# Performance work log

Hardware: AMD Instinct MI355X
Metric: run time of the kernel (lower is better)

The kernel has to match this reference:

```python
import math
import jax, jax.numpy as jnp
from jax import lax

D_MODEL = 1024
BATCH = 16
SEQ = 2048
DEPTH = 2

CTX_LEN = 256
GRID_W = 64
Q_BLOCK = 128
ROPE_THETA = 10000.0
EPS = 1e-6
HEAD_DIM = 64
N_BRANCH = 4
BRANCH_WIDTH = 4 * HEAD_DIM
MLA_HEADS = 4
MLA_Q_LORA = 192
MLA_KV_LORA = 128
MLA_NOPE = 64
MLA_ROPE = 32
MLA_V = 64
MLA_QK = MLA_NOPE + MLA_ROPE
NA_HEADS = 4
NA_ROWS = 8
NA_COLS = 16
DIFF_HEADS = 4
DIFF_DIM = 32
GQA_HEADS = 4
GQA_KV_HEADS = 2
D_FF = 4 * D_MODEL
SPLIT_SIZES = (MLA_Q_LORA, MLA_KV_LORA, MLA_ROPE,
               3 * NA_HEADS * HEAD_DIM,
               3 * DIFF_HEADS * 2 * DIFF_DIM,
               (GQA_HEADS + 2 * GQA_KV_HEADS) * HEAD_DIM,
               N_BRANCH * D_MODEL)
IN_COLS = sum(SPLIT_SIZES)


def rmsnorm(x, g):
    xf = x.astype(jnp.float32)
    y = xf * lax.rsqrt(jnp.mean(xf * xf, axis=-1, keepdims=True) + EPS)
    return (y * g.astype(jnp.float32)).astype(x.dtype)


def modulate(h, shift, scale):
    return h * (1.0 + scale) + shift


def split_last(z, sizes):
    parts, start = [], 0
    for n in sizes:
        parts.append(z[..., start:start + n])
        start += n
    return parts


def flat_heads(o):
    return o.reshape(*o.shape[:2], -1)


def rope_tables(rows, cols, rot_dim):
    n = rot_dim // 4
    inv_freq = jnp.power(ROPE_THETA, -jnp.arange(n, dtype=jnp.float32) / n)
    ang_r = rows.astype(jnp.float32)[:, None] * inv_freq
    ang_c = cols.astype(jnp.float32)[:, None] * inv_freq
    ang = jnp.concatenate([ang_r, ang_r, ang_c, ang_c], axis=-1)
    return jnp.cos(ang), jnp.sin(ang)


def apply_rope(t, cos, sin):
    shape = (cos.shape[0],) + (1,) * (t.ndim - 3) + (cos.shape[-1],)
    cos, sin = cos.reshape(shape), sin.reshape(shape)
    t1, t2, t3, t4 = jnp.split(t, 4, axis=-1)
    rot = jnp.concatenate([-t2, t1, -t4, t3], axis=-1)
    return (t * cos + rot * sin).astype(t.dtype)


def sweep_query_blocks(fn, q):
    B, S = q.shape[:2]
    nb = S // Q_BLOCK
    qb = jnp.moveaxis(q.reshape(B, nb, Q_BLOCK, *q.shape[2:]), 1, 0)
    out = lax.map(fn, qb)
    return jnp.moveaxis(out, 0, 1).reshape(B, S, *out.shape[3:])


def gqa_attention(q, k, v):
    B, _, H, d = q.shape
    n_kv = k.shape[2]
    G = H // n_kv
    scale = d ** -0.5

    def block(qb):
        qb = qb.reshape(B, Q_BLOCK, n_kv, G, d)
        s = jnp.einsum('bqngd,bknd->bngqk', qb, k).astype(jnp.float32) * scale
        p = jax.nn.softmax(s, axis=-1).astype(v.dtype)
        o = jnp.einsum('bngqk,bknd->bqngd', p, v)
        return o.reshape(B, Q_BLOCK, H, v.shape[-1])

    return sweep_query_blocks(block, q)


def mla_mixer(zl, zc, rope, g_qa, w_uq, g_kva, w_ukv, g_q, g_k, need_ctx):
    cos, sin = rope

    def queries(cq):
        q = (rmsnorm(cq, g_qa) @ w_uq).reshape(*cq.shape[:2], MLA_HEADS, MLA_QK)
        return rmsnorm(q, g_q)

    def keys_values(ckv, k_rope):
        kv = (rmsnorm(ckv, g_kva) @ w_ukv).reshape(*ckv.shape[:2], MLA_HEADS, MLA_NOPE + MLA_V)
        k_rope = jnp.broadcast_to(k_rope[:, :, None, :], (*k_rope.shape[:2], MLA_HEADS, MLA_ROPE))
        k = jnp.concatenate([kv[..., :MLA_NOPE], k_rope], axis=-1)
        return rmsnorm(k, g_k), kv[..., MLA_NOPE:]

    def rotate(t):
        return jnp.concatenate([t[..., :MLA_NOPE], apply_rope(t[..., MLA_NOPE:], cos, sin)], axis=-1)

    cq, ckv, kr = zl
    cq_c, ckv_c, kr_c = zc
    ql = rotate(queries(cq))
    kl, vl = keys_values(ckv, kr)
    kl = rotate(kl)
    k_ctx, v_ctx = keys_values(ckv_c, kr_c)
    o = gqa_attention(ql, jnp.concatenate([kl, k_ctx], axis=1), jnp.concatenate([vl, v_ctx], axis=1))
    o_c = flat_heads(gqa_attention(queries(cq_c), k_ctx, v_ctx)) if need_ctx else None
    return flat_heads(o), o_c


def na_mixer(zl, zc, g_q, g_k, rpb, need_ctx):
    def qkv(z):
        z = z.reshape(*z.shape[:2], 3, NA_HEADS, HEAD_DIM)
        return rmsnorm(z[:, :, 0], g_q), rmsnorm(z[:, :, 1], g_k), z[:, :, 2]

    ql, kl, vl = qkv(zl)
    qc, k_ctx, v_ctx = qkv(zc)
    B, S = ql.shape[:2]
    n_rows = S // GRID_W
    win_r = min(NA_ROWS, n_rows)
    win_c = NA_COLS
    n_nb = win_r * win_c
    scale = HEAD_DIM ** -0.5

    def to_grid(t):
        return t.reshape(B, n_rows, GRID_W, NA_HEADS, HEAD_DIM)

    k_grid, v_grid = to_grid(kl), to_grid(vl)
    row_start = jnp.clip(jnp.arange(n_rows) - win_r // 2, 0, n_rows - win_r)
    col = jnp.arange(GRID_W)
    col_idx = jnp.clip(col - win_c // 2, 0, GRID_W - win_c)[:, None] + jnp.arange(win_c)
    dc = col_idx - col[:, None] + (NA_COLS - 1)

    def row_block(args):
        q_row, r = args
        r0 = row_start[r]
        k_nb = jnp.take(lax.dynamic_slice_in_dim(k_grid, r0, win_r, axis=1), col_idx, axis=2)
        v_nb = jnp.take(lax.dynamic_slice_in_dim(v_grid, r0, win_r, axis=1), col_idx, axis=2)
        dr = r0 + jnp.arange(win_r) - r + (NA_ROWS - 1)
        bias = rpb[:, dr[:, None, None], dc[None, :, :]].transpose(0, 2, 1, 3)
        s_nb = jnp.einsum('bqhd,brqchd->bhqrc', q_row, k_nb).astype(jnp.float32) * scale + bias.astype(jnp.float32)
        s_ctx = jnp.einsum('bqhd,bkhd->bhqk', q_row, k_ctx).astype(jnp.float32) * scale
        p = jax.nn.softmax(jnp.concatenate([s_nb.reshape(B, NA_HEADS, GRID_W, n_nb), s_ctx], axis=-1), axis=-1)
        p = p.astype(v_nb.dtype)
        p_nb = p[..., :n_nb].reshape(B, NA_HEADS, GRID_W, win_r, win_c)
        return (jnp.einsum('bhqrc,brqchd->bqhd', p_nb, v_nb)
                + jnp.einsum('bhqk,bkhd->bqhd', p[..., n_nb:], v_ctx))

    out = lax.map(row_block, (jnp.moveaxis(to_grid(ql), 1, 0), jnp.arange(n_rows)))
    o = jnp.moveaxis(out, 0, 1).reshape(B, S, NA_HEADS * HEAD_DIM)
    o_c = flat_heads(gqa_attention(qc, k_ctx, v_ctx)) if need_ctx else None
    return o, o_c


def diff_mixer(zl, zc, rope, g_q, g_k, lq1, lk1, lq2, lk2, g_sub, lam_init, need_ctx):
    cos, sin = rope
    width = DIFF_HEADS * 2 * DIFF_DIM

    def qk(z, which, g):
        t = z[..., which * width:(which + 1) * width].reshape(*z.shape[:2], DIFF_HEADS, 2, DIFF_DIM)
        return rmsnorm(t, g)

    def vals(z):
        return z[..., 2 * width:].reshape(*z.shape[:2], DIFF_HEADS, 2 * DIFF_DIM)

    lam = (jnp.exp(jnp.sum(lq1.astype(jnp.float32) * lk1.astype(jnp.float32)))
           - jnp.exp(jnp.sum(lq2.astype(jnp.float32) * lk2.astype(jnp.float32))) + lam_init)
    scale = DIFF_DIM ** -0.5

    def attend(q, k, v):
        def block(qb):
            s = jnp.einsum('bqhmd,bkhmd->bhmqk', qb, k).astype(jnp.float32) * scale
            p = jax.nn.softmax(s, axis=-1)
            p_diff = (p[:, :, 0] - lam * p[:, :, 1]).astype(v.dtype)
            return jnp.einsum('bhqk,bkhd->bqhd', p_diff, v)
        o = rmsnorm(sweep_query_blocks(block, q), g_sub) * (1.0 - lam_init)
        return flat_heads(o)

    ql = apply_rope(qk(zl, 0, g_q), cos, sin)
    kl = apply_rope(qk(zl, 1, g_k), cos, sin)
    vl = vals(zl)
    k_ctx, v_ctx = qk(zc, 1, g_k), vals(zc)
    o = attend(ql, jnp.concatenate([kl, k_ctx], axis=1), jnp.concatenate([vl, v_ctx], axis=1))
    o_c = attend(qk(zc, 0, g_q), k_ctx, v_ctx) if need_ctx else None
    return o, o_c


def gqa_mixer(zl, zc, rope, g_q, g_k, need_ctx):
    cos, sin = rope
    nq, nkv = GQA_HEADS * HEAD_DIM, GQA_KV_HEADS * HEAD_DIM

    def qkv(z):
        q = rmsnorm(z[..., :nq].reshape(*z.shape[:2], GQA_HEADS, HEAD_DIM), g_q)
        k = rmsnorm(z[..., nq:nq + nkv].reshape(*z.shape[:2], GQA_KV_HEADS, HEAD_DIM), g_k)
        v = z[..., nq + nkv:].reshape(*z.shape[:2], GQA_KV_HEADS, HEAD_DIM)
        return q, k, v

    ql, kl, vl = qkv(zl)
    qc, k_ctx, v_ctx = qkv(zc)
    ql, kl = apply_rope(ql, cos, sin), apply_rope(kl, cos, sin)
    o = gqa_attention(ql, jnp.concatenate([kl, k_ctx], axis=1), jnp.concatenate([vl, v_ctx], axis=1))
    o_c = flat_heads(gqa_attention(qc, k_ctx, v_ctx)) if need_ctx else None
    return flat_heads(o), o_c


def merge_branches(branches, z_gate, w_branch, w_out):
    o = jnp.stack(branches, axis=2)
    proj = jnp.einsum('bsnw,nwd->bsnd', o, w_branch)
    gate = jax.nn.sigmoid(z_gate.reshape(*z_gate.shape[:2], N_BRANCH, D_MODEL))
    return jnp.sum(gate * proj, axis=2) @ w_out


def sq_relu_mlp(h, w_up, w_down):
    return jnp.square(jax.nn.relu(h @ w_up)) @ w_down


def setup_inputs(seed: int = 0) -> dict:
    key = jax.random.key(seed)
    k = jax.random.split(key, 31)
    L, D = DEPTH, D_MODEL

    def nrm(i, shape, scale):
        return scale * jax.random.normal(k[i], shape, jnp.float32)

    def gain(i, shape):
        return 1.0 + nrm(i, shape, 0.1)

    return {
        'x': nrm(0, (BATCH, SEQ, D), 1.0),
        'c': nrm(1, (BATCH, D), 1.0),
        'ctx': nrm(2, (BATCH, CTX_LEN, D), 1.0),
        'c_ctx': nrm(3, (D,), 1.0),
        'w_ada': nrm(4, (L, D, 6 * D), 0.5 * D ** -0.5),
        'b_ada': nrm(5, (L, 6 * D), 0.02),
        'g_norm1': gain(6, (L, D)),
        'g_norm2': gain(7, (L, D)),
        'w_in': nrm(8, (L, D, IN_COLS), D ** -0.5),
        'g_mla_qa': gain(9, (L, MLA_Q_LORA)),
        'w_mla_uq': nrm(10, (L, MLA_Q_LORA, MLA_HEADS * MLA_QK), MLA_Q_LORA ** -0.5),
        'g_mla_kva': gain(11, (L, MLA_KV_LORA)),
        'w_mla_ukv': nrm(12, (L, MLA_KV_LORA, MLA_HEADS * (MLA_NOPE + MLA_V)), MLA_KV_LORA ** -0.5),
        'g_mla_q': gain(13, (L, MLA_QK)),
        'g_mla_k': gain(14, (L, MLA_QK)),
        'g_na_q': gain(15, (L, HEAD_DIM)),
        'g_na_k': gain(16, (L, HEAD_DIM)),
        'na_rpb': nrm(17, (L, NA_HEADS, 2 * NA_ROWS - 1, 2 * NA_COLS - 1), 0.02),
        'g_diff_q': gain(18, (L, DIFF_DIM)),
        'g_diff_k': gain(19, (L, DIFF_DIM)),
        'diff_lq1': nrm(20, (L, DIFF_DIM), 0.1),
        'diff_lk1': nrm(21, (L, DIFF_DIM), 0.1),
        'diff_lq2': nrm(22, (L, DIFF_DIM), 0.1),
        'diff_lk2': nrm(23, (L, DIFF_DIM), 0.1),
        'g_diff_sub': gain(24, (L, 2 * DIFF_DIM)),
        'g_gqa_q': gain(25, (L, HEAD_DIM)),
        'g_gqa_k': gain(26, (L, HEAD_DIM)),
        'w_branch': nrm(27, (L, N_BRANCH, BRANCH_WIDTH, D), BRANCH_WIDTH ** -0.5),
        'w_out': nrm(28, (L, D, D), D ** -0.5),
        'w_up': nrm(29, (L, D, D_FF), D ** -0.5),
# ... rest of the reference not shown
```

## Files before the change

### kernel.hip

```cpp
#include <hip/hip_runtime.h>
#include <hip/hip_cooperative_groups.h>
#include <cstdio>
namespace cg = cooperative_groups;

typedef _Float16 half_t;
typedef __attribute__((ext_vector_type(8))) _Float16 h8;
typedef __attribute__((ext_vector_type(4))) _Float16 h4;
typedef __attribute__((ext_vector_type(4))) float f4;
typedef __attribute__((ext_vector_type(16))) float f16v;

#define DI __device__ __forceinline__
#define LAS __attribute__((address_space(3)))

constexpr int NB = 16, SEQ = 2048, CTX = 256, TOK = 2304, NTOK = NB * TOK;
constexpr float LOG2E = 1.4426950408889634f;
constexpr float EPS = 1e-6f;

constexpr int NQK = 2048;
constexpr int NVT = 768;
constexpr int ZS = 576;
constexpr size_t W_QK = 0;
constexpr size_t W_V = W_QK + (size_t)NQK * 1024;
constexpr size_t W_GATE = W_V + (size_t)NVT * 1024;
constexpr size_t W_BR = W_GATE + (size_t)4096 * 1024;
// ... 104 lines not shown
  }
  nloc = mine > 0u ? mine : 1u; nx = cnt > 0u ? cnt : 1u;
}
DI void xcd_barrier(char* ws_, LAS unsigned char* lds_, int wv_) {
  asm volatile("s_waitcnt vmcnt(0)" ::: "memory");
  __syncthreads();
  if (tid_opaque(wv_) == 0) {
    char* wsl = ws_;
    asm volatile("" : "+s"(wsl));
    unsigned* bar = (unsigned*)(wsl + OFF_BAR);
    volatile LAS unsigned* st = (volatile LAS unsigned*)(lds_ + GEMM_LDS);
    const unsigned x = xb_xcc_id();
    __builtin_amdgcn_s_waitcnt(0);
    unsigned nloc = st[0], nx = st[1];
    if (nloc == 0u) { xcd_barrier_complete(bar, x, nloc, nx); st[0] = nloc; st[1] = nx; }
    const unsigned old = xb_add(&bar[XB_XSUB(x)], 1u);
    const unsigned gen = old / nloc;
    if (old + 1u == (gen + 1u) * nloc) {
      __builtin_amdgcn_fence(__ATOMIC_RELEASE, "agent");
      asm volatile("s_waitcnt vmcnt(0)" ::: "memory");
      const unsigned og = xb_add(&bar[XB_TOP], 1u);
      const unsigned tg = og / nx;
      if (og + 1u == (tg + 1u) * nx) xb_add(&bar[XB_TOPGEN], 1u);
      else XB_SPIN(xb_ld(&bar[XB_TOPGEN]) == tg, bar);
      __builtin_amdgcn_fence(__ATOMIC_ACQUIRE, "agent");
      xb_add(&bar[XB_XGEN(x)], 1u);
      asm volatile("s_waitcnt vmcnt(0)" ::: "memory");
    } else {
      XB_SPIN(xb_ld(&bar[XB_XGEN(x)]) == gen, bar);
      __builtin_amdgcn_fence(__ATOMIC_ACQUIRE, "agent");
      asm volatile("s_waitcnt vmcnt(0)" ::: "memory");
    }
  }
  __syncthreads();
}

DI void phase_mods(float* mods, char* smem, int wv_) {
  const KPtr p = kp();
  float* sil = (float*)smem;
  const int tid = tid_opaque(wv_);
  for (int w = blockIdx.x; w < 192; w += gridDim.x) {
    const int l = w / 96, n0 = (w % 96) * 64;
    __syncthreads();
    for (int idx = tid; idx < 17 * 1024; idx += NTHR) {
      const int b = idx >> 10, k = idx & 1023;
      const float v = (b < 16) ? p->c[b * 1024 + k] : p->c_ctx[k];
      sil[idx] = v / (1.f + expf(-v));
    }
    __syncthreads();
    const int kq = tid >> 6, nn = tid & 63;
    float acc[17];
#pragma unroll
    for (int b = 0; b < 17; ++b) acc[b] = 0.f;
    const float* wp = p->w_ada + (size_t)l * 1024 * 6144 + (size_t)(kq * 128) * 6144 + n0 + nn;
    const float* sp = sil + kq * 128;
#pragma unroll 4
    for (int k = 0; k < 128; ++k) {
      const float wv = wp[(size_t)k * 6144];
#pragma unroll
      for (int b = 0; b < 17; ++b) acc[b] += sp[b * 1024 + k] * wv;
    }
    __syncthreads();
    float* red = (float*)smem;
#pragma unroll
    for (int b = 0; b < 17; ++b) red[(kq * 17 + b) * 64 + nn] = acc[b];
    __syncthreads();
    for (int idx = tid; idx < 17 * 64; idx += NTHR) {
      float s = p->b_ada[l * 6144 + n0 + (idx & 63)];
#pragma unroll
      for (int q = 0; q < 8; ++q) s += red[q * 17 * 64 + idx];
      mods[((size_t)l * 17 + (idx >> 6)) * 6144 + n0 + (idx & 63)] = s;
    }
  }
  __syncthreads();
}

DI void tconv_job(const float* src, int ld, int c0, int K, int Kvalid, int Nvalid, int Npad, half_t* dst, int& base,
                  float* tile, int wv_) {
  const int nnt = Npad / 64, tot = (K / 64) * nnt;
  const int G = gridDim.x;
  const int start = (int)((blockIdx.x + G - (base % G)) % G);
  const int tid_ = tid_opaque(wv_);
  const int tx = tid_ & 63, ty = tid_ >> 6;
  for (int t = start; t < tot; t += G) {
    const int kt = t / nnt, nt = t % nnt;
    __syncthreads();
#pragma unroll 4
    for (int i = 0; i < 8; ++i) {
      const int k = i * 8 + ty, n = nt * 64 + tx;
      tile[k * 65 + tx] = (n < Nvalid && kt * 64 + k < Kvalid) ? src[(size_t)(kt * 64 + k) * ld + c0 + n] : 0.f;
    }
    __syncthreads();
#pragma unroll 4
    for (int i = 0; i < 8; ++i) {
      const int n = i * 8 + ty;
      dst[(size_t)(nt * 64 + n) * K + kt * 64 + tx] = (half_t)tile[tx * 65 + n];
    }
  }
  base += tot;
}

DI void phase_norm(const float* xl, const float* xc, const float* gam, const float* mods_l, int sh_off,
                   int sc_off, half_t* h, bool skip_ctx, const float* part, float* xc_store, int wv_) {
  const int tid_ = tid_opaque(wv_);
  const int wave = tid_ >> 6, lane = tid_ & 63;
  for (int g = blockIdx.x * NWAVE + wave; g < NTOK; g += gridDim.x * NWAVE) {
    const int b = g / TOK, t = g - b * TOK;
    const bool isctx = t >= SEQ;
    if (isctx && skip_ctx) continue;
    const float* src = isctx ? xc + ((size_t)b * CTX + (t - SEQ)) * 1024 : xl + ((size_t)b * SEQ + t) * 1024;
    const float* mod = mods_l + (size_t)(isctx ? 16 : b) * 6144;
    float4 v[4];
    float ss = 0.f;
#pragma unroll
    for (int i = 0; i < 4; ++i) {
      v[i] = *(const float4*)(src + i * 256 + lane * 4);
      ss += v[i].x * v[i].x + v[i].y * v[i].y + v[i].z * v[i].z + v[i].w * v[i].w;
    }
    if (isctx && part != nullptr) {
      const size_t ro = ((size_t)b * CTX + (t - SEQ)) * 1024;
      ss = 0.f;
#pragma unroll
      for (int i = 0; i < 4; ++i) {
#pragma unroll
        for (int ks = 0; ks < 4; ++ks) {
          const float4 pv = *(const float4*)(part + (size_t)ks * NB * CTX * 1024 + ro + i * 256 + lane * 4);
          v[i].x += pv.x; v[i].y += pv.y; v[i].z += pv.z; v[i].w += pv.w;
        }
        ss += v[i].x * v[i].x + v[i].y * v[i].y + v[i].z * v[i].z + v[i].w * v[i].w;
        if (xc_store != nullptr) *(float4*)(xc_store + ro + i * 256 + lane * 4) = v[i];
      }
    }
    ss = wave_sum(ss);
    const float rstd = rsqrtf(ss * (1.f / 1024.f) + EPS);
#pragma unroll
    for (int i = 0; i < 4; ++i) {
      const int col = i * 256 + lane * 4;
      const float4 gg = *(const float4*)(gam + col);
      const float4 sc = *(const float4*)(mod + sc_off + col);
      const float4 sh = *(const float4*)(mod + sh_off + col);
      h4 o;
      o[0] = (half_t)(v[i].x * rstd * gg.x * (1.f + sc.x) + sh.x);
      o[1] = (half_t)(v[i].y * rstd * gg.y * (1.f + sc.y) + sh.y);
      o[2] = (half_t)(v[i].z * rstd * gg.z * (1.f + sc.z) + sh.z);
      o[3] = (half_t)(v[i].w * rstd * gg.w * (1.f + sc.w) + sh.w);
      *(h4*)(h + (size_t)g * 1024 + col) = o;
    }
  }
}

constexpr int BK = 64, HALF = 128, HTB = HALF * BK * 2;
DI int lds_byte(int r, int c) { const int st = (r >> 4) * 2 + (c >> 5), rr = r & 15, cc = c & 31, ob = rr * 64 + cc * 2; return st * 1024 + (ob ^ (((ob >> 9) & 1) << 5)); }
DI void stage_rc(int b, int& R, int& C) { const int st = b / 1024, sb = b % 1024, swz = sb ^ (((sb >> 9) & 1) << 5); R = (st >> 1) * 16 + swz / 64; C = (st & 1) * 32 + (swz % 64) / 2; }
DI int perm32(int rho) { const int n = rho >> 4, i = rho & 15; return 8 * (i >> 2) + 4 * n + (i & 3); }

struct GUnit { const char* A; const char* B; int nt, pm, pn, aux, ks; };

DI bool tile_map(int L, int nM, int nN, int& pm, int& pn) {
  const int nwg = nM * nN;
  if (L >= nwg) return false;
  int wgid = L;
  { const int q = nwg / 8, r = nwg % 8, xcd = wgid % 8, off = wgid / 8; wgid = (xcd < r ? xcd * (q + 1) : r * (q + 1) + (xcd - r) * q) + off; }
  const int nig = 8 * nN, gid = wgid / nig, fm = gid * 8, gsz = (nM - fm) < 8 ? (nM - fm) : 8;
  pm = fm + ((wgid % nig) % gsz); pn = (wgid % nig) / gsz;
  return true;
}

template <bool PERM, class Sched, class Epi>
DI void gemm256(LAS unsigned char* lds, const Sched& S, const Epi& E, int wv_) {
  const int tid = tid_opaque(wv_), wid = __builtin_amdgcn_readfirstlane(tid >> 6), lane = tid & 63, wr = wid >> 2, wc = wid & 3, fr = lane & 15, fq = lane >> 4;
  unsigned cvA0, cvA1, cvB0, cvB1;
  { int R, C;
    stage_rc(tid * 16, R, C); cvA0 = (unsigned)R * S.lda2 + C * 2; cvB0 = (unsigned)(PERM ? ((R & ~31) + perm32(R & 31)) : R) * S.ldb2 + C * 2;
    stage_rc(tid * 16 + 8192, R, C); cvA1 = (unsigned)R * S.lda2 + C * 2; cvB1 = (unsigned)(PERM ? ((R & ~31) + perm32(R & 31)) : R) * S.ldb2 + C * 2; }
  const size_t chA = (size_t)HALF * S.lda2, chB = (size_t)HALF * S.ldb2;
  const size_t kstep = (size_t)(BK * 2);
  const unsigned ldsw = (unsigned)wid * 1024u;
  const int aoff = lds_byte(wr * 64 + fr, fq * 8), boff = lds_byte(wc * 32 + fr, fq * 8);
#define G_SA(b, h) (((b) * 2 + (h)) * HTB)
#define G_SB(b, h) ((4 + (b) * 2 + (h)) * HTB)
#define G_STAGE(bufoff, gbase, v0, v1) do { \
    __builtin_amdgcn_global_load_lds((const unsigned*)((const char*)(gbase) + (v0)), (LAS unsigned*)(lds + (bufoff) + ldsw), 16, 0, 0); \
    __builtin_amdgcn_global_load_lds((const unsigned*)((const char*)(gbase) + (v1)), (LAS unsigned*)(lds + (bufoff) + ldsw + 8192), 16, 0, 0); } while (0)
#define G_LDA(dst, b, h) do { _Pragma("unroll") for (int m = 0; m < 4; ++m) _Pragma("unroll") for (int k = 0; k < 2; ++k) dst[m][k] = *(const LAS h8*)(lds + G_SA(b, h) + aoff + m * 2048 + k * 1024); } while (0)
#define G_LDB(dst, b, h) do { _Pragma("unroll") for (int n = 0; n < 2; ++n) _Pragma("unroll") for (int k = 0; k < 2; ++k) dst[n][k] = *(const LAS h8*)(lds + G_SB(b, h) + boff + n * 2048 + k * 1024); } while (0)
#define G_MMA(ai, bj, At, Bt) do { __builtin_amdgcn_s_setprio(1); _Pragma("unroll") for (int m = 0; m < 4; ++m) _Pragma("unroll") for (int n = 0; n < 2; ++n) _Pragma("unroll") for (int k = 0; k < 2; ++k) \
    acc[ai][bj][m][n] = __builtin_amdgcn_mfma_f32_16x16x32_f16(Bt[n][k], At[m][k], acc[ai][bj][m][n], 0, 0, 0); __builtin_amdgcn_s_setprio(0); } while (0)
#define G_WAIT_V(n) asm volatile("s_waitcnt vmcnt(" #n ")" ::: "memory")
#define G_WAIT_L(n) asm volatile("s_waitcnt lgkmcnt(" #n ")" ::: "memory")
#define G_BAR __builtin_amdgcn_s_barrier()
#define G_SCHED __builtin_amdgcn_sched_barrier(0)
  GUnit cur, nxt;
  int ui = 0;
  if (!S.next(0, cur)) return;
  f4 acc[2][2][4][2];
#pragma unroll
  for (int a = 0; a < 2; ++a)
#pragma unroll
    for (int b = 0; b < 2; ++b)
#pragma unroll
      for (int m = 0; m < 4; ++m)
#pragma unroll
        for (int n = 0; n < 2; ++n) acc[a][b][m][n] = f4{0.f, 0.f, 0.f, 0.f};
  h8 At[4][2], B0[2][2], B1[2][2];
  const char* cA = cur.A;
  const char* cB = cur.B;
  G_STAGE(G_SB(0, 0), cB, cvB0, cvB1); G_STAGE(G_SA(0, 0), cA, cvA0, cvA1); G_STAGE(G_SB(0, 1), cB + chB, cvB0, cvB1); G_STAGE(G_SA(0, 1), cA + chA, cvA0, cvA1);
  if (wr == 1) G_BAR;
  G_WAIT_V(4); G_BAR;
  G_STAGE(G_SB(1, 0), cB + kstep, cvB0, cvB1); G_STAGE(G_SA(1, 0), cA + kstep, cvA0, cvA1); G_STAGE(G_SB(1, 1), cB + chB + kstep, cvB0, cvB1);
  G_WAIT_V(6); G_BAR;
  for (;;) {
    const bool has_next = S.next(ui + 1, nxt);
    const char* nA = has_next ? nxt.A : cA;
    const char* nB = has_next ? nxt.B : cB;
    int nt = cur.nt;
    asm volatile("" : "+s"(nt));
    for (int t = 0; t < nt; t += 2) {
      const bool last = (t == nt - 2);
      const char* a1 = cA + (size_t)(t + 1) * kstep;
      const char* a2 = last ? nA : cA + (size_t)(t + 2) * kstep;
      const char* b2 = last ? nB : cB + (size_t)(t + 2) * kstep;
      const char* a3 = a2 + kstep;
      const char* b3 = b2 + kstep;
      G_LDB(B0, 0, 0); G_SCHED; G_LDA(At, 0, 0); G_STAGE(G_SA(1, 1), a1 + chA, cvA0, cvA1);
      G_WAIT_L(8); G_BAR; G_WAIT_L(0); G_MMA(0, 0, At, B0); G_BAR; G_SCHED;
      G_LDB(B1, 0, 1); G_STAGE(G_SB(0, 0), b2, cvB0, cvB1);
      G_BAR; G_WAIT_L(0); G_MMA(0, 1, At, B1); G_BAR;
      G_LDA(At, 0, 1); G_STAGE(G_SA(0, 0), a2, cvA0, cvA1);
      G_BAR; G_WAIT_L(0); G_MMA(1, 0, At, B0); G_BAR; G_SCHED;
// ... 193 lines not shown
    }
    const int L2 = L - nfull;
    if (L2 >= nctx * nN * 4) return false;
    const int ks = L2 & 3, t = L2 >> 2;
    u.pm = t / nN; u.pn = t - u.pm * nN;
    const int kq = K >> 2;
    u.A = (const char*)(A + (size_t)row0_of(u.pm, 2) * K + ks * kq); u.B = (const char*)(B + (size_t)u.pn * 256 * K + ks * kq);
    u.nt = kq >> 6; u.aux = 1; u.ks = ks;
    return true;
  }
};
struct EpiResid {
  const float* xl_src; float* xl_dst; float* part; const float* mods_l; int gt_off;
  DI void operator()(const f4 (&acc)[2][2][4][2], const GUnit& u, int wr, int wc, int fr, int fq) const {
    const bool isctx = u.aux == 1;
    const int g0 = row0_of(u.pm, isctx ? 2 : 1), b = g0 / TOK, t0 = g0 - b * TOK;
    const int col0 = u.pn * 256 + wc * 32;
    const size_t rowoff = (size_t)(wr * 64) * 1024 + col0;
    const char* src = (const char*)(xl_src + ((size_t)b * SEQ + (isctx ? 0 : t0)) * 1024 + rowoff);
    char* dst = (char*)(xl_dst + ((size_t)b * SEQ + (isctx ? 0 : t0)) * 1024 + rowoff);
    const char* gt = (const char*)(mods_l + (size_t)(isctx ? 16 : b) * 6144 + gt_off + col0);
    const unsigned lo = (unsigned)(fr * 1024 + 4 * fq) * 4u, glo = (unsigned)(4 * fq) * 4u;
    f4 gv[2][2];
#pragma unroll
    for (int bj = 0; bj < 2; ++bj)
#pragma unroll
      for (int n = 0; n < 2; ++n) gv[bj][n] = *(const f4*)(gt + (bj * 128 + n * 16) * 4 + glo);
    if (!isctx) {
#pragma unroll
      for (int ai = 0; ai < 2; ++ai)
#pragma unroll
        for (int mh = 0; mh < 2; ++mh) {
          f4 xv[2][2][2];
#pragma unroll
          for (int mm = 0; mm < 2; ++mm)
#pragma unroll
            for (int bj = 0; bj < 2; ++bj)
#pragma unroll
              for (int n = 0; n < 2; ++n)
                xv[mm][bj][n] = *(const f4*)(src + ((size_t)(ai * 128 + (mh * 2 + mm) * 16) * 1024 + bj * 128 + n * 16) * 4 + lo);
#pragma unroll
          for (int mm = 0; mm < 2; ++mm)
#pragma unroll
            for (int bj = 0; bj < 2; ++bj)
#pragma unroll
              for (int n = 0; n < 2; ++n)
                *(f4*)(dst + ((size_t)(ai * 128 + (mh * 2 + mm) * 16) * 1024 + bj * 128 + n * 16) * 4 + lo) =
                    xv[mm][bj][n] + gv[bj][n] * acc[ai][bj][mh * 2 + mm][n];
        }
    } else {
      char* pp = (char*)(part + ((size_t)u.ks * NB * CTX + (size_t)b * CTX + (t0 - SEQ) + wr * 64) * 1024 + col0);
#pragma unroll
      for (int ai = 0; ai < 2; ++ai)
#pragma unroll
        for (int m = 0; m < 4; ++m)
#pragma unroll
          for (int bj = 0; bj < 2; ++bj)
#pragma unroll
            for (int n = 0; n < 2; ++n)
              *(f4*)(pp + ((size_t)(ai * 128 + m * 16) * 1024 + bj * 128 + n * 16) * 4 + lo) = gv[bj][n] * acc[ai][bj][m][n];
    }
  }
};
struct EpiUp {
  half_t* ubuf; int skip_ctx;
  DI void operator()(const f4 (&acc)[2][2][4][2], const GUnit& u, int wr, int wc, int fr, int fq) const {
    const int g0 = row0_of(u.pm, skip_ctx);
    char* rb = (char*)(ubuf + (size_t)(g0 + wr * 64) * 4096 + u.pn * 256 + wc * 32);
    const unsigned lo = (unsigned)(fr * 4096 + 8 * fq) * 2u;
#pragma unroll
    for (int ai = 0; ai < 2; ++ai)
#pragma unroll
      for (int m = 0; m < 4; ++m)
#pragma unroll
        for (int bj = 0; bj < 2; ++bj) {
          f4 a = acc[ai][bj][m][0], c = acc[ai][bj][m][1];
#pragma unroll
          for (int j = 0; j < 4; ++j) { a[j] = fmaxf(a[j], 0.f); a[j] *= a[j]; c[j] = fmaxf(c[j], 0.f); c[j] *= c[j]; }
          *(h8*)(rb + ((size_t)(ai * 128 + m * 16) * 4096 + bj * 128) * 2 + lo) = pack8(a, c);
        }
  }
};

template <int DLEN, int LPR, int ROPE, bool KR>
DI void norm_rows(half_t* base, int stride, int nrows, const float* gain, float oscale, const half_t* zmla, int wv_) {
  const int tid_ = tid_opaque(wv_);
  const int lane = tid_ & 63, wave = tid_ >> 6;
  constexpr int RPW = 64 / LPR;
  const int s = lane % LPR, sub = lane / LPR;
  const bool active = s * 8 < DLEN;
  float gn[8];
#pragma unroll
  for (int i = 0; i < 8; ++i) gn[i] = active ? gain[s * 8 + i] : 0.f;
  for (int r0 = (blockIdx.x * NWAVE + wave) * RPW; r0 < nrows; r0 += gridDim.x * NWAVE * RPW) {
    const int rho = r0 + sub;
    const int t = rho % TOK;
    half_t* ptr = base + (size_t)rho * stride + s * 8;
    const half_t* src = ptr;
    if (KR && s >= 8) {
      const int b = rho / (4 * TOK);
      src = zmla + ((size_t)b * TOK + t) * ZS + 512 + (s - 8) * 8;
    }
    float f[8];
    float ss = 0.f;
    if (active) {
      const h8 v = *(const h8*)src;
#pragma unroll
      for (int i = 0; i < 8; ++i) { f[i] = (float)v[i]; ss += f[i] * f[i]; }
    } else {
#pragma unroll
      for (int i = 0; i < 8; ++i) f[i] = 0.f;
    }
#pragma unroll
    for (int o = LPR / 2; o > 0; o >>= 1) ss += __shfl_xor(ss, o);
    const float rstd = rsqrtf(ss * (1.f / DLEN) + EPS);
#pragma unroll
    for (int i = 0; i < 8; ++i) f[i] = f[i] * rstd * gn[i];
    if (ROPE != 0) {
      constexpr int PX = (ROPE == 64) ? 2 : 1;
      float pf[8];
#pragma unroll
      for (int i = 0; i < 8; ++i) pf[i] = __shfl_xor(f[i], PX);
      constexpr int RB = (DLEN - ROPE) / 8;
      if (t < SEQ && s >= RB && active) {
        const int sr = s - RB;
        const int q = (ROPE == 64) ? (sr >> 1) : sr;
        const float pos = (float)((q < 2) ? (t >> 6) : (t & 63));
        const float sgn = (q & 1) ? 1.f : -1.f;
#pragma unroll
        for (int i = 0; i < 8; ++i) {
          const int idx = (ROPE == 64) ? ((sr & 1) * 8 + i) : i;
          constexpr float NF = (ROPE == 64) ? 16.f : 8.f;
          const float invf = exp2f(-(float)idx * (13.287712379549449f / NF));
          const float ang = pos * invf;
          float sn, cs;
          sincosf(ang, &sn, &cs);
          f[i] = f[i] * cs + sgn * pf[i] * sn;
        }
      }
    }
    if (active) {
      h8 o;
#pragma unroll
      for (int i = 0; i < 8; ++i) o[i] = (half_t)(f[i] * oscale);
      *(h8*)ptr = o;
    }
  }
}

constexpr int ATT_STAGE = 22528, ATT_VOFF = 13312, ATT_STASH = 49152;
template <int DQ, bool NA, int NQG>
DI void attn_wg(const half_t* Qp, const half_t* Kp, const half_t* Vp, int q0, bool active, int seg0_start, int seg0_tiles,
                int seg1_start, int seg1_tiles, const float* rpb_h, int rq, char* smem, int tid, f16v (&O)[2][NQG]) {
  constexpr int NKS = DQ / 16, KSTR = DQ + 8, VSTR = 72, CPK = DQ / 8, KCH = 64 * CPK;
  const int lane = tid & 63, r = lane & 31, h = lane >> 5;
  h8 qf[NQG][NKS];
#pragma unroll
  for (int qg = 0; qg < NQG; ++qg)
#pragma unroll
    for (int ks = 0; ks < NKS; ++ks) qf[qg][ks] = *(const h8*)(Qp + (size_t)(q0 + qg * 32 + r) * DQ + ks * 16 + h * 8);
  float mrun[NQG], lrun[NQG];
#pragma unroll
  for (int qg = 0; qg < NQG; ++qg) { mrun[qg] = -1e30f; lrun[qg] = 0.f; }
#pragma unroll
  for (int a = 0; a < 2; ++a)
#pragma unroll
    for (int c = 0; c < NQG; ++c)
#pragma unroll
      for (int i = 0; i < 16; ++i) O[a][c][i] = 0.f;
  const int ntiles = seg0_tiles + seg1_tiles;
  const int kc0 = tid, kc1 = tid + 512;
  const half_t* kg0 = Kp + kc0 * 8;
  const half_t* kg1 = Kp + kc1 * 8;
  const half_t* vg = Vp + (size_t)(tid >> 3) * TOK + (tid & 7) * 8;
  const int ks0 = (kc0 / CPK) * KSTR + (kc0 % CPK) * 8, ks1 = (kc1 / CPK) * KSTR + (kc1 % CPK) * 8, vs0 = (tid >> 3) * VSTR + (tid & 7) * 8;
  uint4 kreg0 = {0, 0, 0, 0}, kreg1 = {0, 0, 0, 0}, vreg;
  const int r0w = min(max(rq - 4, 0), 24);
  {
    const int k0 = (0 < seg0_tiles) ? seg0_start : seg1_start;
    if (kc0 < KCH) kreg0 = *(const uint4*)(kg0 + (size_t)k0 * DQ);
    if (DQ == 96 && kc1 < KCH) kreg1 = *(const uint4*)(kg1 + (size_t)k0 * DQ);
    vreg = *(const uint4*)(vg + k0);
    if (kc0 < KCH) *(uint4*)((half_t*)smem + ks0) = kreg0;
    if (DQ == 96 && kc1 < KCH) *(uint4*)((half_t*)smem + ks1) = kreg1;
    *(uint4*)((half_t*)(smem + ATT_VOFF) + vs0) = vreg;
  }
  __syncthreads();
  for (int it = 0; it < ntiles; ++it) {
    const int k0 = (it < seg0_tiles) ? seg0_start + it * 64 : seg1_start + (it - seg0_tiles) * 64;
    const bool more = it + 1 < ntiles;
    if (more) {
      const int itn = it + 1;
      const int k1 = (itn < seg0_tiles) ? seg0_start + itn * 64 : seg1_start + (itn - seg0_tiles) * 64;
      if (kc0 < KCH) kreg0 = *(const uint4*)(kg0 + (size_t)k1 * DQ);
      if (DQ == 96 && kc1 < KCH) kreg1 = *(const uint4*)(kg1 + (size_t)k1 * DQ);
      vreg = *(const uint4*)(vg + k1);
    }
    const half_t* ksm = (const half_t*)(smem + (it & 1) * ATT_STAGE) + r * KSTR + h * 8;
    const half_t* vsm = (const half_t*)(smem + (it & 1) * ATT_STAGE + ATT_VOFF) + r * VSTR + h * 4;
    const bool masked = NA && it < seg0_tiles;
    const int krow = k0 >> 6;
    const bool need = active && (!masked || (krow >= r0w && krow < r0w + 8));
    if (need) {
#pragma unroll 1
      for (int st = 0; st < 2; ++st) {
        f16v S[NQG];
#pragma unroll
        for (int qg = 0; qg < NQG; ++qg)
#pragma unroll
          for (int i = 0; i < 16; ++i) S[qg][i] = 0.f;
#pragma unroll
        for (int ks = 0; ks < NKS; ++ks) {
          const h8 kf = *(const h8*)(ksm + (st * 32) * KSTR + ks * 16);
#pragma unroll
          for (int qg = 0; qg < NQG; ++qg) S[qg] = __builtin_amdgcn_mfma_f32_32x32x16_f16(kf, qf[qg][ks], S[qg], 0, 0, 0);
        }
        if (masked) {
          const int cb = st * 32;
          const int dr = krow - rq + 7;
#pragma unroll
// ... 253 lines not shown
#pragma unroll
          for (int j = 0; j < 4; ++j) { a[j] *= (float)gq[m][bj][j]; c[j] *= (float)gq[m][bj][4 + j]; }
          if (br > 0) {
#pragma unroll
            for (int j = 0; j < 4; ++j) { a[j] += (float)mq[m][bj][j]; c[j] += (float)mq[m][bj][4 + j]; }
          }
          *(h8*)(mp + ((size_t)(ai * 128 + m * 16) * 1024 + bj * 128) * 2 + mlo) = pack8(a, c);
        }
    }
  }
};

__global__ void __launch_bounds__(NTHR) hybrid_block_megakernel(Params p) {
  __shared__ __attribute__((aligned(16))) char smem[SMEM_BYTES];
  char* ws = kp()->ws;
  if (ws == nullptr) cg::this_grid().sync();
  half_t* W = (half_t*)(ws + OFF_W);
  float* mods = (float*)(ws + OFF_MOD);
  float* xc = (float*)(ws + OFF_XC);
  half_t* hbuf = (half_t*)(ws + OFF_H);
  half_t* big = (half_t*)(ws + OFF_BIG);
  float* part = (float*)(ws + OFF_PART);
  LAS unsigned char* lds = (LAS unsigned char*)smem;
  const int G = gridDim.x, cblk = blockIdx.x;

  const int wv_ = __builtin_amdgcn_readfirstlane((int)threadIdx.x >> 6);
  volatile LAS unsigned* st = (volatile LAS unsigned*)(lds + GEMM_LDS);
  if (threadIdx.x < 4) st[threadIdx.x] = 0u;
  __syncthreads();
  xcd_barrier_post((unsigned*)(ws + OFF_BAR), wv_);

  phase_mods(mods, smem, wv_);
  {
    int base = 0;
    float* tile = (float*)smem;
    for (int l = 0; l < 2; ++l) {
      half_t* Wl = W + (size_t)l * W_LAYER;
      const float* win = kp()->w_in + (size_t)l * 1024 * 6496;
      tconv_job(win, 6496, 0, 1024, 1024, 192, 256, Wl + W_QK, base, tile, wv_);
      tconv_job(win, 6496, 192, 1024, 1024, 128, 256, Wl + W_QK + (size_t)256 * 1024, base, tile, wv_);
      tconv_job(win, 6496, 320, 1024, 1024, 32, 64, Wl + W_QK + (size_t)512 * 1024, base, tile, wv_);
      tconv_job(win, 6496, 352, 1024, 1024, 256, 256, Wl + W_QK + (size_t)576 * 1024, base, tile, wv_);
      tconv_job(win, 6496, 608, 1024, 1024, 256, 256, Wl + W_QK + (size_t)832 * 1024, base, tile, wv_);
      tconv_job(win, 6496, 1120, 1024, 1024, 256, 256, Wl + W_QK + (size_t)1088 * 1024, base, tile, wv_);
      tconv_job(win, 6496, 1376, 1024, 1024, 256, 256, Wl + W_QK + (size_t)1344 * 1024, base, tile, wv_);
      tconv_job(win, 6496, 1888, 1024, 1024, 256, 256, Wl + W_QK + (size_t)1600 * 1024, base, tile, wv_);
      tconv_job(win, 6496, 2144, 1024, 1024, 128, 192, Wl + W_QK + (size_t)1856 * 1024, base, tile, wv_);
      tconv_job(win, 6496, 864, 1024, 1024, 256, 256, Wl + W_V, base, tile, wv_);
      tconv_job(win, 6496, 1632, 1024, 1024, 256, 256, Wl + W_V + (size_t)256 * 1024, base, tile, wv_);
      tconv_job(win, 6496, 2272, 1024, 1024, 128, 256, Wl + W_V + (size_t)512 * 1024, base, tile, wv_);
      tconv_job(win, 6496, 2400, 1024, 1024, 4096, 4096, Wl + W_GATE, base, tile, wv_);
      for (int br = 0; br < 4; ++br)
        tconv_job(kp()->w_branch + ((size_t)l * 4 + br) * 256 * 1024, 1024, 0, 256, 256, 1024, 1024, Wl + W_BR + (size_t)br * 1024 * 256, base, tile, wv_);
      tconv_job(kp()->w_out + (size_t)l * 1024 * 1024, 1024, 0, 1024, 1024, 1024, 1024, Wl + W_OUT, base, tile, wv_);
      tconv_job(kp()->w_up + (size_t)l * 1024 * 4096, 4096, 0, 1024, 1024, 4096, 4096, Wl + W_UP, base, tile, wv_);
      tconv_job(kp()->w_down + (size_t)l * 4096 * 1024, 1024, 0, 4096, 4096, 1024, 1024, Wl + W_DOWN, base, tile, wv_);
      tconv_job(kp()->w_mla_uq + (size_t)l * 192 * 384, 384, 0, 256, 192, 384, 512, Wl + W_UQ, base, tile, wv_);
      for (int hh = 0; hh < 4; ++hh) {
        tconv_job(kp()->w_mla_ukv + (size_t)l * 128 * 512, 512, hh * 128, 256, 128, 64, 64, Wl + W_UK + (size_t)hh * 64 * 256, base, tile, wv_);
        tconv_job(kp()->w_mla_ukv + (size_t)l * 128 * 512, 512, hh * 128 + 64, 256, 128, 64, 64, Wl + W_UV + (size_t)hh * 64 * 256, base, tile, wv_);
      }
    }
  }
  xcd_barrier(ws, lds, wv_);

  for (int l = 0; l < 2; ++l) {
    const bool need_ctx = (l == 0);
    const bool skip_ctx = !need_ctx;
    const half_t* Wl = W + (size_t)l * W_LAYER;
    const float* mods_l = mods + (size_t)l * 17 * 6144;
    const float* xl_src = (l == 0) ? kp()->x : kp()->out;
    const float* xc_src = (l == 0) ? kp()->ctx : xc;
    const int nrt = skip_ctx ? 128 : 144;

    phase_norm(xl_src, xc_src, kp()->g_norm1 + l * 1024, mods_l, 0, 1024, hbuf, false, (l == 1) ? part : nullptr, nullptr, wv_);
    xcd_barrier(ws, lds, wv_);
    {
      SchedInproj S{hbuf, Wl, G, cblk};
      EpiInproj E{big};
      gemm256<true>(lds, S, E, wv_);
    }
    xcd_barrier(ws, lds, wv_);
    {
      half_t* zmla = big + B_ZMLA;
      norm_rows<192, 32, 0, false>(zmla, ZS, NTOK, kp()->g_mla_qa + l * 192, 1.f, nullptr, wv_);
      norm_rows<128, 16, 0, false>(zmla + 256, ZS, NTOK, kp()->g_mla_kva + l * 128, 1.f, nullptr, wv_);
      norm_rows<64, 8, 0, false>(big + B_QNA, 64, NTOK * 4, kp()->g_na_q + l * 64, 0.125f * LOG2E, nullptr, wv_);
      norm_rows<64, 8, 0, false>(big + B_KNA, 64, NTOK * 4, kp()->g_na_k + l * 64, 1.f, nullptr, wv_);
      norm_rows<32, 4, 32, false>(big + B_QDF, 32, NTOK * 8, kp()->g_diff_q + l * 32, 0.17677669529663687f * LOG2E, nullptr, wv_);
      norm_rows<32, 4, 32, false>(big + B_KDF, 32, NTOK * 8, kp()->g_diff_k + l * 32, 1.f, nullptr, wv_);
      norm_rows<64, 8, 64, false>(big + B_QG, 64, NTOK * 4, kp()->g_gqa_q + l * 64, 0.125f * LOG2E, nullptr, wv_);
      norm_rows<64, 8, 64, false>(big + B_KG, 64, NTOK * 2, kp()->g_gqa_k + l * 64, 1.f, nullptr, wv_);
    }
    xcd_barrier(ws, lds, wv_);
    {
      SchedMlaQK S{Wl, big + B_ZMLA, G, cblk};
      EpiMla E{big};
      gemm256<true>(lds, S, E, wv_);
      SchedMlaV S2{Wl, big + B_ZMLA, G, cblk};
      gemm256<true>(lds, S2, E, wv_);
    }
    xcd_barrier(ws, lds, wv_);
    norm_rows<96, 16, 32, false>(big + B_QM, 96, NTOK * 4, kp()->g_mla_q + l * 96, 0.10206207261596575f * LOG2E, nullptr, wv_);
    norm_rows<96, 16, 32, true>(big + B_KM, 96, NTOK * 4, kp()->g_mla_k + l * 96, 1.f, big + B_ZMLA, wv_);
    xcd_barrier(ws, lds, wv_);
    phase_attn(l, big, need_ctx, smem, wv_);
    xcd_barrier(ws, lds, wv_);
    {
      const int nsp = need_ctx ? 3 : 2;
      for (int j = 0; j < nsp; ++j) {
        const int mode = (j < 2) ? 1 : 2, pm0 = (j < 2) ? j * 64 : 0, cnt = (j < 2) ? 64 : 16;
        {
          SchedGate S{hbuf, Wl, pm0, cnt, G, cblk, mode};
          EpiGate E{big + B_G0, pm0};
          gemm256<true>(lds, S, E, wv_);
        }
        xcd_barrier(ws, lds, wv_);
        {
          SchedProj S{big + B_O, Wl, pm0, cnt, G, cblk, mode};
          EpiProj E{big + B_G0, big + B_M, pm0, mode};
          gemm256<true>(lds, S, E, wv_);
        }
        xcd_barrier(ws, lds, wv_);
      }
    }
    {
      SchedResid S{big + B_M, Wl + W_OUT, 1024, 4, need_ctx ? 16 : 0, G, cblk, 2048u, 2048u};
      EpiResid E{xl_src, kp()->out, part, mods_l, 2048};
      gemm256<false>(lds, S, E, wv_);
    }
    xcd_barrier(ws, lds, wv_);
    phase_norm(kp()->out, xc_src, kp()->g_norm2 + l * 1024, mods_l, 3072, 4096, hbuf, skip_ctx, need_ctx ? part : nullptr, need_ctx ? xc : nullptr, wv_);
    xcd_barrier(ws, lds, wv_);
    {
      SchedRows S{hbuf, Wl + W_UP, 1024, nrt, 16, G, cblk, skip_ctx ? 1 : 0, 2048u, 2048u};
      EpiUp E{big + B_U, skip_ctx ? 1 : 0};
      gemm256<true>(lds, S, E, wv_);
    }
    xcd_barrier(ws, lds, wv_);
    {
      SchedResid S{big + B_U, Wl + W_DOWN, 4096, 4, need_ctx ? 16 : 0, G, cblk, 8192u, 8192u};
      EpiResid E{kp()->out, kp()->out, part, mods_l, 5120};
      gemm256<false>(lds, S, E, wv_);
    }
    if (l == 0) xcd_barrier(ws, lds, wv_);
  }
}

extern "C" void kernel_launch(void* const* d_in, const int* in_sizes, int n_in, void* d_out, int out_size, void* d_ws,
                              size_t ws_size, hipStream_t stream) {
  static int grid_blocks = 0;
  if (!grid_blocks) {
    int dev = 0, cus = 0, per_cu = 0;
    (void)hipGetDevice(&dev);
    (void)hipDeviceGetAttribute(&cus, hipDeviceAttributeMultiprocessorCount, dev);
    (void)hipOccupancyMaxActiveBlocksPerMultiprocessor(&per_cu, hybrid_block_megakernel, NTHR, 0);
    if (per_cu < 1) fprintf(stderr, "occupancy query returned %d\n", per_cu);
    grid_blocks = cus;
  }
  if (ws_size < WS_NEED) fprintf(stderr, "workspace too small: %zu < %zu\n", ws_size, (size_t)WS_NEED);
  (void)hipMemsetAsync((char*)d_ws + OFF_BAR, 0, XCD_BAR_WORDS * 4, stream);
  Params p{};
  const float** pf = (const float**)&p;
  for (int i = 0; i < 31; ++i) pf[i] = (const float*)d_in[i];
  p.out = (float*)d_out;
  p.ws = (char*)d_ws;
  void* args[] = {&p};
  hipError_t e = hipLaunchCooperativeKernel((void*)hybrid_block_megakernel, dim3(grid_blocks), dim3(NTHR), args, 0, stream);
  if (e != hipSuccess) fprintf(stderr, "cooperative launch failed: %s (grid %d)\n", hipGetErrorString(e), grid_blocks);
}
```

Measured before the change: 5.060 ms.

## Precompute RoPE sin/cos tables in LDS and batch loads in norm and transpose phases

Replaces the per-element exp2f/sincosf in the RoPE path of norm_rows with lookups into a cos/sin table built in shared memory before each norm phase. It also restructures phase_norm to issue the global loads for two rows before reducing either, and makes the weight-transpose job fetch two tiles into registers before the shared-memory writes. This raises memory-level parallelism and removes transcendental work, at the cost of more registers, extra block syncs for the table build, and doubled LDS tile usage in the transpose.

```diff
diff --git a/kernel.hip b/kernel.hip
--- a/kernel.hip
+++ b/kernel.hip
@@ -210,70 +210,96 @@
   const int start = (int)((blockIdx.x + G - (base % G)) % G);
   const int tid_ = tid_opaque(wv_);
   const int tx = tid_ & 63, ty = tid_ >> 6;
-  for (int t = start; t < tot; t += G) {
-    const int kt = t / nnt, nt = t % nnt;
+  for (int t = start; t < tot; t += 2 * G) {
+    const int t2 = t + G;
+    const bool has2 = t2 < tot;
+    const int kt = t / nnt, nt = t % nnt, kt2 = has2 ? t2 / nnt : kt, nt2 = has2 ? t2 % nnt : nt;
+    float r0[8], r1[8];
+#pragma unroll
+    for (int i = 0; i < 8; ++i) {
+      const int k = i * 8 + ty, n = nt * 64 + tx, n2 = nt2 * 64 + tx;
+      r0[i] = (n < Nvalid && kt * 64 + k < Kvalid) ? src[(size_t)(kt * 64 + k) * ld + c0 + n] : 0.f;
+      r1[i] = (has2 && n2 < Nvalid && kt2 * 64 + k < Kvalid) ? src[(size_t)(kt2 * 64 + k) * ld + c0 + n2] : 0.f;
+    }
     __syncthreads();
-#pragma unroll 4
+#pragma unroll
     for (int i = 0; i < 8; ++i) {
-      const int k = i * 8 + ty, n = nt * 64 + tx;
-      tile[k * 65 + tx] = (n < Nvalid && kt * 64 + k < Kvalid) ? src[(size_t)(kt * 64 + k) * ld + c0 + n] : 0.f;
+      tile[(i * 8 + ty) * 65 + tx] = r0[i];
+      tile[64 * 65 + (i * 8 + ty) * 65 + tx] = r1[i];
     }
     __syncthreads();
-#pragma unroll 4
+#pragma unroll
     for (int i = 0; i < 8; ++i) {
       const int n = i * 8 + ty;
       dst[(size_t)(nt * 64 + n) * K + kt * 64 + tx] = (half_t)tile[tx * 65 + n];
+      if (has2) dst[(size_t)(nt2 * 64 + n) * K + kt2 * 64 + tx] = (half_t)tile[64 * 65 + tx * 65 + n];
     }
   }
   base += tot;
 }
 
+struct NormRow { const float* mod; int g, b, t; bool valid, isctx; };
+DI void norm_load(int g, const float* xl, const float* xc, const float* mods_l, bool skip_ctx, int lane, float4 (&v)[4], NormRow& r) {
+  r.g = g; r.valid = g < NTOK;
+  const int gg = r.valid ? g : 0;
+  r.b = gg / TOK; r.t = gg - r.b * TOK;
+  r.isctx = r.t >= SEQ;
+  if (r.isctx && skip_ctx) r.valid = false;
+  const float* src = r.isctx ? xc + ((size_t)r.b * CTX + (r.t - SEQ)) * 1024 : xl + ((size_t)r.b * SEQ + r.t) * 1024;
+  r.mod = mods_l + (size_t)(r.isctx ? 16 : r.b) * 6144;
+  if (r.valid) {
+#pragma unroll
+    for (int i = 0; i < 4; ++i) v[i] = *(const float4*)(src + i * 256 + lane * 4);
+  } else {
+#pragma unroll
+    for (int i = 0; i < 4; ++i) v[i] = float4{0.f, 0.f, 0.f, 0.f};
+  }
+}
+DI void norm_finish(float4 (&v)[4], const NormRow& r, const float* gam, int sh_off, int sc_off, half_t* h, const float* part, float* xc_store, int lane) {
+  if (r.valid && r.isctx && part != nullptr) {
+    const size_t ro = ((size_t)r.b * CTX + (r.t - SEQ)) * 1024;
+#pragma unroll
+    for (int i = 0; i < 4; ++i) {
+#pragma unroll
+      for (int ks = 0; ks < 4; ++ks) {
+        const float4 pv = *(const float4*)(part + (size_t)ks * NB * CTX * 1024 + ro + i * 256 + lane * 4);
+        v[i].x += pv.x; v[i].y += pv.y; v[i].z += pv.z; v[i].w += pv.w;
+      }
+      if (xc_store != nullptr) *(float4*)(xc_store + ro + i * 256 + lane * 4) = v[i];
+    }
+  }
+  float ss = 0.f;
+#pragma unroll
+  for (int i = 0; i < 4; ++i) ss += v[i].x * v[i].x + v[i].y * v[i].y + v[i].z * v[i].z + v[i].w * v[i].w;
+  ss = wave_sum(ss);
+  if (!r.valid) return;
+  const float rstd = rsqrtf(ss * (1.f / 1024.f) + EPS);
+#pragma unroll
+  for (int i = 0; i < 4; ++i) {
+    const int col = i * 256 + lane * 4;
+    const float4 gg = *(const float4*)(gam + col);
+    const float4 sc = *(const float4*)(r.mod + sc_off + col);
+    const float4 sh = *(const float4*)(r.mod + sh_off + col);
+    h4 o;
+    o[0] = (half_t)(v[i].x * rstd * gg.x * (1.f + sc.x) + sh.x);
+    o[1] = (half_t)(v[i].y * rstd * gg.y * (1.f + sc.y) + sh.y);
+    o[2] = (half_t)(v[i].z * rstd * gg.z * (1.f + sc.z) + sh.z);
+    o[3] = (half_t)(v[i].w * rstd * gg.w * (1.f + sc.w) + sh.w);
+    *(h4*)(h + (size_t)r.g * 1024 + col) = o;
+  }
+}
 DI void phase_norm(const float* xl, const float* xc, const float* gam, const float* mods_l, int sh_off,
                    int sc_off, half_t* h, bool skip_ctx, const float* part, float* xc_store, int wv_) {
   const int tid_ = tid_opaque(wv_);
   const int wave = tid_ >> 6, lane = tid_ & 63;
-  for (int g = blockIdx.x * NWAVE + wave; g < NTOK; g += gridDim.x * NWAVE) {
-    const int b = g / TOK, t = g - b * TOK;
-    const bool isctx = t >= SEQ;
-    if (isctx && skip_ctx) continue;
-    const float* src = isctx ? xc + ((size_t)b * CTX + (t - SEQ)) * 1024 : xl + ((size_t)b * SEQ + t) * 1024;
-    const float* mod = mods_l + (size_t)(isctx ? 16 : b) * 6144;
-    float4 v[4];
-    float ss = 0.f;
-#pragma unroll
-    for (int i = 0; i < 4; ++i) {
-      v[i] = *(const float4*)(src + i * 256 + lane * 4);
-      ss += v[i].x * v[i].x + v[i].y * v[i].y + v[i].z * v[i].z + v[i].w * v[i].w;
-    }
-    if (isctx && part != nullptr) {
-      const size_t ro = ((size_t)b * CTX + (t - SEQ)) * 1024;
-      ss = 0.f;
-#pragma unroll
-      for (int i = 0; i < 4; ++i) {
-#pragma unroll
-        for (int ks = 0; ks < 4; ++ks) {
-          const float4 pv = *(const float4*)(part + (size_t)ks * NB * CTX * 1024 + ro + i * 256 + lane * 4);
-          v[i].x += pv.x; v[i].y += pv.y; v[i].z += pv.z; v[i].w += pv.w;
-        }
-        ss += v[i].x * v[i].x + v[i].y * v[i].y + v[i].z * v[i].z + v[i].w * v[i].w;
-        if (xc_store != nullptr) *(float4*)(xc_store + ro + i * 256 + lane * 4) = v[i];
-      }
-    }
-    ss = wave_sum(ss);
-    const float rstd = rsqrtf(ss * (1.f / 1024.f) + EPS);
-#pragma unroll
-    for (int i = 0; i < 4; ++i) {
-      const int col = i * 256 + lane * 4;
-      const float4 gg = *(const float4*)(gam + col);
-      const float4 sc = *(const float4*)(mod + sc_off + col);
-      const float4 sh = *(const float4*)(mod + sh_off + col);
-      h4 o;
-      o[0] = (half_t)(v[i].x * rstd * gg.x * (1.f + sc.x) + sh.x);
-      o[1] = (half_t)(v[i].y * rstd * gg.y * (1.f + sc.y) + sh.y);
-      o[2] = (half_t)(v[i].z * rstd * gg.z * (1.f + sc.z) + sh.z);
-      o[3] = (half_t)(v[i].w * rstd * gg.w * (1.f + sc.w) + sh.w);
-      *(h4*)(h + (size_t)g * 1024 + col) = o;
-    }
+  const int stride = gridDim.x * NWAVE;
+  for (int g = blockIdx.x * NWAVE + wave; g < NTOK; g += 2 * stride) {
+    float4 v0[4], v1[4];
+    NormRow r0, r1;
+    norm_load(g, xl, xc, mods_l, skip_ctx, lane, v0, r0);
+    norm_load(g + stride, xl, xc, mods_l, skip_ctx, lane, v1, r1);
+    norm_finish(v0, r0, gam, sh_off, sc_off, h, part, xc_store, lane);
+    norm_finish(v1, r1, gam, sh_off, sc_off, h, part, xc_store, lane);
   }
 }
 
@@ -633,8 +659,23 @@
   }
 };
 
+DI void build_rope_tables(float2* tab, int wv_) {
+  const int tid_ = tid_opaque(wv_);
+  __syncthreads();
+  for (int idx = tid_; idx < 512 + 1024; idx += NTHR) {
+    const bool big = idx >= 512;
+    const int j = big ? idx - 512 : idx;
+    const int pos = big ? (j >> 4) : (j >> 3), i = big ? (j & 15) : (j & 7);
+    const float invf = exp2f(-(float)i * (13.287712379549449f / (big ? 16.f : 8.f)));
+    const float ang = (float)pos * invf;
+    float sn, cs;
+    sincosf(ang, &sn, &cs);
+    tab[idx] = float2{cs, sn};
+  }
+  __syncthreads();
+}
 template <int DLEN, int LPR, int ROPE, bool KR>
-DI void norm_rows(half_t* base, int stride, int nrows, const float* gain, float oscale, const half_t* zmla, int wv_) {
+DI void norm_rows(half_t* base, int stride, int nrows, const float* gain, float oscale, const half_t* zmla, const float2* rtab, int wv_) {
   const int tid_ = tid_opaque(wv_);
   const int lane = tid_ & 63, wave = tid_ >> 6;
   constexpr int RPW = 64 / LPR;
@@ -676,17 +717,14 @@
       if (t < SEQ && s >= RB && active) {
         const int sr = s - RB;
         const int q = (ROPE == 64) ? (sr >> 1) : sr;
-        const float pos = (float)((q < 2) ? (t >> 6) : (t & 63));
+        const int pos = (q < 2) ? (t >> 6) : (t & 63);
         const float sgn = (q & 1) ? 1.f : -1.f;
+        constexpr int NFI = (ROPE == 64) ? 16 : 8;
+        const float2* tb = rtab + ((ROPE == 64) ? 512 : 0) + pos * NFI + ((ROPE == 64) ? (sr & 1) * 8 : 0);
 #pragma unroll
         for (int i = 0; i < 8; ++i) {
-          const int idx = (ROPE == 64) ? ((sr & 1) * 8 + i) : i;
-          constexpr float NF = (ROPE == 64) ? 16.f : 8.f;
-          const float invf = exp2f(-(float)idx * (13.287712379549449f / NF));
-          const float ang = pos * invf;
-          float sn, cs;
-          sincosf(ang, &sn, &cs);
-          f[i] = f[i] * cs + sgn * pf[i] * sn;
+          const float2 cssn = tb[i];
+          f[i] = f[i] * cssn.x + sgn * pf[i] * cssn.y;
         }
       }
     }
@@ -1106,15 +1144,16 @@
     }
     xcd_barrier(ws, lds, wv_);
     {
+      build_rope_tables((float2*)smem, wv_);
       half_t* zmla = big + B_ZMLA;
-      norm_rows<192, 32, 0, false>(zmla, ZS, NTOK, kp()->g_mla_qa + l * 192, 1.f, nullptr, wv_);
-      norm_rows<128, 16, 0, false>(zmla + 256, ZS, NTOK, kp()->g_mla_kva + l * 128, 1.f, nullptr, wv_);
-      norm_rows<64, 8, 0, false>(big + B_QNA, 64, NTOK * 4, kp()->g_na_q + l * 64, 0.125f * LOG2E, nullptr, wv_);
-      norm_rows<64, 8, 0, false>(big + B_KNA, 64, NTOK * 4, kp()->g_na_k + l * 64, 1.f, nullptr, wv_);
-      norm_rows<32, 4, 32, false>(big + B_QDF, 32, NTOK * 8, kp()->g_diff_q + l * 32, 0.17677669529663687f * LOG2E, nullptr, wv_);
-      norm_rows<32, 4, 32, false>(big + B_KDF, 32, NTOK * 8, kp()->g_diff_k + l * 32, 1.f, nullptr, wv_);
-      norm_rows<64, 8, 64, false>(big + B_QG, 64, NTOK * 4, kp()->g_gqa_q + l * 64, 0.125f * LOG2E, nullptr, wv_);
-      norm_rows<64, 8, 64, false>(big + B_KG, 64, NTOK * 2, kp()->g_gqa_k + l * 64, 1.f, nullptr, wv_);
+      norm_rows<192, 32, 0, false>(zmla, ZS, NTOK, kp()->g_mla_qa + l * 192, 1.f, nullptr, (const float2*)smem, wv_);
+      norm_rows<128, 16, 0, false>(zmla + 256, ZS, NTOK, kp()->g_mla_kva + l * 128, 1.f, nullptr, (const float2*)smem, wv_);
+      norm_rows<64, 8, 0, false>(big + B_QNA, 64, NTOK * 4, kp()->g_na_q + l * 64, 0.125f * LOG2E, nullptr, (const float2*)smem, wv_);
+      norm_rows<64, 8, 0, false>(big + B_KNA, 64, NTOK * 4, kp()->g_na_k + l * 64, 1.f, nullptr, (const float2*)smem, wv_);
+      norm_rows<32, 4, 32, false>(big + B_QDF, 32, NTOK * 8, kp()->g_diff_q + l * 32, 0.17677669529663687f * LOG2E, nullptr, (const float2*)smem, wv_);
+      norm_rows<32, 4, 32, false>(big + B_KDF, 32, NTOK * 8, kp()->g_diff_k + l * 32, 1.f, nullptr, (const float2*)smem, wv_);
+      norm_rows<64, 8, 64, false>(big + B_QG, 64, NTOK * 4, kp()->g_gqa_q + l * 64, 0.125f * LOG2E, nullptr, (const float2*)smem, wv_);
+      norm_rows<64, 8, 64, false>(big + B_KG, 64, NTOK * 2, kp()->g_gqa_k + l * 64, 1.f, nullptr, (const float2*)smem, wv_);
     }
     xcd_barrier(ws, lds, wv_);
     {
@@ -1125,8 +1164,9 @@
       gemm256<true>(lds, S2, E, wv_);
     }
     xcd_barrier(ws, lds, wv_);
-    norm_rows<96, 16, 32, false>(big + B_QM, 96, NTOK * 4, kp()->g_mla_q + l * 96, 0.10206207261596575f * LOG2E, nullptr, wv_);
-    norm_rows<96, 16, 32, true>(big + B_KM, 96, NTOK * 4, kp()->g_mla_k + l * 96, 1.f, big + B_ZMLA, wv_);
+    build_rope_tables((float2*)smem, wv_);
+    norm_rows<96, 16, 32, false>(big + B_QM, 96, NTOK * 4, kp()->g_mla_q + l * 96, 0.10206207261596575f * LOG2E, nullptr, (const float2*)smem, wv_);
+    norm_rows<96, 16, 32, true>(big + B_KM, 96, NTOK * 4, kp()->g_mla_k + l * 96, 1.f, big + B_ZMLA, (const float2*)smem, wv_);
     xcd_barrier(ws, lds, wv_);
     phase_attn(l, big, need_ctx, smem, wv_);
     xcd_barrier(ws, lds, wv_);
```

Measured after the change: 4.854 ms. 4.1% less time.
